# Optimization experiments

Hardware: AMD Instinct MI355X
Metric: run time of the kernel (lower is better)

The kernel has to match this reference:

```python
import math
import jax, jax.numpy as jnp
from jax import lax
import numpy as np

D_MODEL = 1024
BATCH = 8
SEQ = 4096
DEPTH = 4

GRID_W = 64
CTX_LEN = 256
EPS = 1e-6

MLA_HEADS = 4
MLA_Q_LORA = 256
MLA_KV_LORA = 128
MLA_NOPE = 128
MLA_ROPE = 64
MLA_V = 128
MLA_WIDTH = MLA_HEADS * MLA_V
MLA_SCALE = (MLA_NOPE + MLA_ROPE) ** -0.5
ROPE_BASE = 10000.0
Q_BLOCK = 128

CM_GROUPS = 4
CM_WIDTH = 256
CM_GROUP_DIM = CM_WIDTH // CM_GROUPS
CM_CHUNK = 128

SSD_WIDTH = 256
SSD_HEAD_DIM = 64
SSD_HEADS = SSD_WIDTH // SSD_HEAD_DIM
SSD_GROUPS = 2
SSD_STATE = 128
SSD_CONV = 3
SSD_CHUNK = 128
SSD_CONV_DIM = SSD_WIDTH + 2 * SSD_GROUPS * SSD_STATE

MIX_WIDTH = MLA_WIDTH + CM_WIDTH + SSD_WIDTH
D_FF = 4 * D_MODEL

IN_PARTS = [MLA_Q_LORA, MLA_KV_LORA, MLA_ROPE, 2 * CM_WIDTH, SSD_WIDTH, SSD_CONV_DIM, 2 * SSD_HEADS]
IN_WIDTH = sum(IN_PARTS)
IN_SPLIT_IDX = [int(i) for i in np.cumsum(IN_PARTS)[:-1]]


def rmsnorm(x, g):
    xf = x.astype(jnp.float32)
    y = xf * lax.rsqrt(jnp.mean(xf * xf, axis=-1, keepdims=True) + EPS)
    return (y * g.astype(jnp.float32)).astype(x.dtype)


def layernorm(x, g):
    xf = x.astype(jnp.float32)
    mu = jnp.mean(xf, axis=-1, keepdims=True)
    var = jnp.mean(jnp.square(xf - mu), axis=-1, keepdims=True)
    return ((xf - mu) * lax.rsqrt(var + EPS) * g.astype(jnp.float32)).astype(x.dtype)


def modulate(h, shift, scale):
    return h * (1 + scale) + shift


def split_projection(p):
    return jnp.split(p, IN_SPLIT_IDX, axis=-1)


def axial_rope_angles(n_tokens):
    rows_n = n_tokens // GRID_W
    row = jnp.repeat(jnp.arange(rows_n, dtype=jnp.float32), GRID_W)
    col = jnp.tile(jnp.arange(GRID_W, dtype=jnp.float32), rows_n)
    axis_dim = MLA_ROPE // 2
    inv_freq = ROPE_BASE ** (-jnp.arange(0, axis_dim, 2, dtype=jnp.float32) / axis_dim)
    return row[:, None] * inv_freq, col[:, None] * inv_freq


def rotate_half(x, ang):
    x1, x2 = jnp.split(x, 2, axis=-1)
    cos = jnp.cos(ang)[None, :, None, :].astype(x.dtype)
    sin = jnp.sin(ang)[None, :, None, :].astype(x.dtype)
    return jnp.concatenate([x1 * cos - x2 * sin, x1 * sin + x2 * cos], axis=-1)


def apply_axial_rope(x, ang_row, ang_col):
    xr, xc = jnp.split(x, 2, axis=-1)
    return jnp.concatenate([rotate_half(xr, ang_row), rotate_half(xc, ang_col)], axis=-1)


def mla_q(x_q, g_q, w_uq):
    b, l, _ = x_q.shape
    q = (rmsnorm(x_q, g_q) @ w_uq).reshape(b, l, MLA_HEADS, MLA_NOPE + MLA_ROPE)
    return q[..., :MLA_NOPE], q[..., MLA_NOPE:]


def mla_kv(x_kv, x_kr, g_kv, w_ukv):
    b, l, _ = x_kv.shape
    kv = (rmsnorm(x_kv, g_kv) @ w_ukv).reshape(b, l, MLA_HEADS, MLA_NOPE + MLA_V)
    return kv[..., :MLA_NOPE], x_kr[:, :, None, :], kv[..., MLA_NOPE:]


def join_heads(nope, rope):
    rope = jnp.broadcast_to(rope, nope.shape[:-1] + (MLA_ROPE,))
    return jnp.concatenate([nope, rope], axis=-1)


def softmax_attend(q, k, v):
    s = jnp.einsum('bqhd,bkhd->bhqk', q, k).astype(jnp.float32) * MLA_SCALE
    p = jax.nn.softmax(s, axis=-1).astype(v.dtype)
    return jnp.einsum('bhqk,bkhd->bqhd', p, v)


def blocked_attention(q, k, v):
    b, l, h, d = q.shape
    nb = l // Q_BLOCK
    qb = q.reshape(b, nb, Q_BLOCK, h, d).transpose(1, 0, 2, 3, 4)
    o = lax.map(lambda blk: softmax_attend(blk, k, v), qb)
    return o.transpose(1, 0, 2, 3, 4).reshape(b, l, h * v.shape[-1])


def chunk_token_mlp(x_cm, g_norm, w_s, b_s):
    b, l, _ = x_cm.shape
    u, v = jnp.split(jax.nn.gelu(x_cm), 2, axis=-1)
    v = layernorm(v, g_norm).reshape(b, l // CM_CHUNK, CM_CHUNK, CM_GROUPS, CM_GROUP_DIM)
    v = jnp.einsum('gts,bcsgd->bctgd', w_s, v) + b_s.T[:, :, None]
    return u * v.reshape(b, l, CM_WIDTH)


def depthwise_conv(x, w, bias):
    ch = x.shape[-1]
    y = lax.conv_general_dilated(x, w[:, None, :], window_strides=(1,),
                                 padding=[(SSD_CONV // 2, SSD_CONV // 2)],
                                 dimension_numbers=('NWC', 'WIO', 'NWC'),
                                 feature_group_count=ch)
    return y + bias


def segsum(a):
    t = a.shape[-1]
    x = jnp.broadcast_to(a[..., None], a.shape + (t,))
    x = jnp.where(jnp.tril(jnp.ones((t, t), dtype=bool), -1), x, 0.0)
    xs = jnp.cumsum(x, axis=-2)
    return jnp.where(jnp.tril(jnp.ones((t, t), dtype=bool), 0), xs, -jnp.inf)


def ssd_chunked_scan(x, a, bm, cm, init_state, want_y):
    b, l, h, p = x.shape
    nc = l // SSD_CHUNK
    x = x.reshape(b, nc, SSD_CHUNK, h, p)
    bm = bm.reshape(b, nc, SSD_CHUNK, h, -1)
    cm = cm.reshape(b, nc, SSD_CHUNK, h, -1)
    a = a.reshape(b, nc, SSD_CHUNK, h).transpose(0, 3, 1, 2)
    a_cum = jnp.cumsum(a, axis=-1)
    decay_to_end = jnp.exp(a_cum[..., -1:] - a_cum).transpose(0, 2, 3, 1)[..., None]
    chunk_states = jnp.einsum('bclhn,bclhp->bchpn', bm * decay_to_end, x)
    states = jnp.concatenate([init_state[:, None], chunk_states], axis=1)
    chunk_decay = jnp.exp(segsum(jnp.pad(a_cum[..., -1], ((0, 0), (0, 0), (1, 0)))))
    states = jnp.einsum('bhzc,bchpn->bzhpn', chunk_decay, states)
    final_state = states[:, -1]
    if not want_y:
        return None, final_state
    scores = jnp.einsum('bclhn,bcshn->bhcls', cm, bm) * jnp.exp(segsum(a))
    y_diag = jnp.einsum('bhcls,bcshp->bclhp', scores, x)
    decay_from_start = jnp.exp(a_cum).transpose(0, 2, 3, 1)[..., None]
    y_off = jnp.einsum('bclhn,bchpn->bclhp', cm * decay_from_start, states[:, :-1])
    return (y_diag + y_off).reshape(b, l, h, p), final_state


def flip_seq(t, rev):
    return jnp.flip(t, axis=1) if rev else t


def ssd_mixer(z, xbc, dt_raw, conv_w, conv_b, dt_bias, a_log, d_skip, g_norm, init_states, want_y):
    b, l, _ = xbc.shape
    f32 = jnp.float32
    xbc = jax.nn.silu(depthwise_conv(xbc, conv_w, conv_b)).astype(f32)
    xs, bm, cm = jnp.split(xbc, [SSD_WIDTH, SSD_WIDTH + SSD_GROUPS * SSD_STATE], axis=-1)
    xs = xs.reshape(b, l, SSD_HEADS, SSD_HEAD_DIM)
    rep = SSD_HEADS // SSD_GROUPS
    bm = jnp.repeat(bm.reshape(b, l, SSD_GROUPS, SSD_STATE), rep, axis=2)
    cm = jnp.repeat(cm.reshape(b, l, SSD_GROUPS, SSD_STATE), rep, axis=2)
    dt = jax.nn.softplus(dt_raw.astype(f32).reshape(b, l, 2, SSD_HEADS) + dt_bias.astype(f32))
    a = -jnp.exp(a_log.astype(f32))
    d = d_skip.astype(f32)
    ys, finals = [], []
    for direction in range(2):
        rev = direction == 1
        dt_d = flip_seq(dt[:, :, direction], rev)
        x_d = flip_seq(xs, rev)
        y_d, fin = ssd_chunked_scan(x_d * dt_d[..., None], dt_d * a[direction],
                                    flip_seq(bm, rev), flip_seq(cm, rev),
                                    init_states[direction].astype(f32), want_y)
        finals.append(fin)
        if want_y:
            ys.append(flip_seq(y_d, rev) + d[direction][:, None] * xs)
    final_states = jnp.stack(finals)
    if not want_y:
        return None, final_states
    y = (ys[0] + ys[1]).reshape(b, l, SSD_WIDTH).astype(z.dtype)
    return rmsnorm(y * jax.nn.silu(z), g_norm), final_states


def sq_relu_mlp(h, w1, w2):
    return jnp.square(jax.nn.relu(h @ w1)) @ w2


def setup_inputs(seed: int = 0) -> dict:
    key = jax.random.key(seed)
    ks = jax.random.split(key, 32)
    f32 = jnp.float32

    def nrm(k, shape, scale):
        return jax.random.normal(k, shape, f32) * scale

    def gain(k, shape):
        return 1.0 + 0.05 * jax.random.normal(k, shape, f32)

    dt0 = jnp.exp(jax.random.uniform(ks[20], (DEPTH, 2, SSD_HEADS), f32, math.log(1e-3), math.log(1e-1)))
    return {
        'x': nrm(ks[0], (BATCH, SEQ, D_MODEL), 1.0),
        'c': nrm(ks[1], (BATCH, D_MODEL), 1.0),
        'ctx': nrm(ks[2], (BATCH, CTX_LEN, D_MODEL), 1.0),
        'c_ctx': nrm(ks[3], (D_MODEL,), 1.0),
        'w_ada': nrm(ks[4], (DEPTH, D_MODEL, 6 * D_MODEL), 0.5 * D_MODEL ** -0.5),
        'b_ada': nrm(ks[5], (DEPTH, 6 * D_MODEL), 0.02),
        'g_pre_mix': gain(ks[6], (DEPTH, D_MODEL)),
        'g_post_mix': gain(ks[7], (DEPTH, D_MODEL)),
        'g_pre_ff': gain(ks[8], (DEPTH, D_MODEL)),
        'g_post_ff': gain(ks[9], (DEPTH, D_MODEL)),
        'w_in': nrm(ks[10], (DEPTH, D_MODEL, IN_WIDTH), D_MODEL ** -0.5),
        'g_q': gain(ks[11], (DEPTH, MLA_Q_LORA)),
        'w_uq': nrm(ks[12], (DEPTH, MLA_Q_LORA, MLA_HEADS * (MLA_NOPE + MLA_ROPE)), MLA_Q_LORA ** -0.5),
        'g_kv': gain(ks[13], (DEPTH, MLA_KV_LORA)),
        'w_ukv': nrm(ks[14], (DEPTH, MLA_KV_LORA, MLA_HEADS * (MLA_NOPE + MLA_V)), MLA_KV_LORA ** -0.5),
        'cm_norm_g': gain(ks[15], (DEPTH, CM_WIDTH)),
        'cm_w_s': nrm(ks[16], (DEPTH, CM_GROUPS, CM_CHUNK, CM_CHUNK), CM_CHUNK ** -0.5),
        'cm_b_s': 1.0 + nrm(ks[17], (DEPTH, CM_GROUPS, CM_CHUNK), 0.02),
        'ssd_conv_w': nrm(ks[18], (DEPTH, SSD_CONV, SSD_CONV_DIM), SSD_CONV ** -0.5),
        'ssd_conv_b': nrm(ks[19], (DEPTH, SSD_CONV_DIM), 0.02),
        'ssd_dt_bias': dt0 + jnp.log(-jnp.expm1(-dt0)),
        'ssd_a_log': jnp.log(jax.random.uniform(ks[21], (DEPTH, 2, SSD_HEADS), f32, 1.0, 16.0)),
        'ssd_d': gain(ks[22], (DEPTH, 2, SSD_HEADS)),
        'ssd_norm_g': gain(ks[23], (DEPTH, SSD_WIDTH)),
        'w_out': nrm(ks[24], (DEPTH, MIX_WIDTH, D_MODEL), MIX_WIDTH ** -0.5),
        'w_ff1': nrm(ks[25], (DEPTH, D_MODEL, D_FF), D_MODEL ** -0.5),
        'w_ff2': nrm(ks[26], (DEPTH, D_FF, D_MODEL), D_FF ** -0.5),
    }


def reference(x, c, ctx, c_ctx, w_ada, b_ada, g_pre_mix, g_post_mix, g_pre_ff, g_post_ff,
              w_in, g_q, w_uq, g_kv, w_ukv, cm_norm_g, cm_w_s, cm_b_s,
              ssd_conv_w, ssd_conv_b, ssd_dt_bias, ssd_a_log, ssd_d, ssd_norm_g,
              w_out, w_ff1, w_ff2):
    b, n_lat, _ = x.shape
    n_ctx = ctx.shape[1]
    ang_row, ang_col = axial_rope_angles(n_lat)
# ... rest of the reference not shown
```

## Files before the change

### kernel.hip

```cpp
#include <hip/hip_runtime.h>
#include <hip/hip_cooperative_groups.h>
#include <cstdio>
namespace cg = cooperative_groups;

#define DI __device__ __forceinline__
typedef unsigned short u16;
using bf16x8 = __attribute__((ext_vector_type(8))) short;
using s16x4 = __attribute__((ext_vector_type(4))) short;
using f32x16 = __attribute__((ext_vector_type(16))) float;
using u32x4 = __attribute__((ext_vector_type(4))) unsigned;
using u32x2 = __attribute__((ext_vector_type(2))) unsigned;
using f32x4 = __attribute__((ext_vector_type(4))) float;
typedef __bf16 bf2_t __attribute__((ext_vector_type(2)));
typedef float f2_t __attribute__((ext_vector_type(2)));
#define MFMA(a, b, c) __builtin_amdgcn_mfma_f32_32x32x16_bf16((a), (b), (c), 0, 0, 0)

constexpr int NB = 8, SEQ = 4096, CTX = 256, SP = 4352, T = NB * SP, D = 1024, DFF = 4096;
constexpr int NIN = 1992, NINP = 2048, NCH = 34, DEPTH = 4;
constexpr int NTHR = 512;
constexpr int VT = 256;
constexpr int VSMEM = 75 * 1024;
constexpr int SMEM_BYTES = 2 * VSMEM;
constexpr float EPS = 1e-6f;
constexpr int CNT_STRIDE = 160;

struct Params {
  const float *x, *c, *ctx, *c_ctx, *w_ada, *b_ada, *g_pre_mix, *g_post_mix, *g_pre_ff, *g_post_ff, *w_in, *g_q, *w_uq,
      *g_kv, *w_ukv, *cm_norm_g, *cm_w_s, *cm_b_s, *conv_w, *conv_b, *dt_bias, *a_log, *ssd_d, *ssd_norm_g, *w_out,
      *w_ff1, *w_ff2;
  float* out;
  u16 *wt_in, *wt_uq, *wt_ukv, *wt_out, *wt_ff1, *wt_ff2, *wsb;
  float *mod, *ropetab, *atot, *xctx;
  u16 *P, *Q, *Kn, *Kr, *Vt, *Hd;
  u16* Y;
  float* dtraw;
  u16* H;
  float* CS;
  u16* F;
  float* ytmp;
  int* cnt;
};

DI int ltid() { int t = threadIdx.x; asm volatile("" : "+v"(t)); return t; }
DI int lbid() { int t = blockIdx.x; asm volatile("" : "+s"(t)); return t; }
DI void st_wt(void* ptr, u32x4 v) { asm volatile("global_store_dwordx4 %0, %1, off sc0 sc1" ::"v"(ptr), "v"(v) : "memory"); }
DI int crow(int e, int h) { return (e & 3) + 8 * (e >> 2) + 4 * h; }
DI unsigned pack2(float a, float b) {
  f2_t v = {a, b};
  bf2_t r = __builtin_convertvector(v, bf2_t);
  return __builtin_bit_cast(unsigned, r);
}
DI u16 f2bf(float a) { return (u16)(pack2(a, 0.f) & 0xffffu); }
DI float bf2f(u16 v) { return __uint_as_float(((unsigned)v) << 16); }
DI float bflo(unsigned w) { return __uint_as_float(w << 16); }
DI float bfhi(unsigned w) { return __uint_as_float(w & 0xffff0000u); }
DI bf16x8 pack8(float a0, float a1, float a2, float a3, float a4, float a5, float a6, float a7) {
  u32x4 u;
  u.x = pack2(a0, a1); u.y = pack2(a2, a3); u.z = pack2(a4, a5); u.w = pack2(a6, a7);
  return __builtin_bit_cast(bf16x8, u);
}
DI float wave_sum(float v) {
#pragma unroll
  for (int o = 32; o > 0; o >>= 1) v += __shfl_xor(v, o);
  return v;
}
DI float silu_f(float y) { return y * __builtin_amdgcn_rcpf(1.f + __expf(-y)); }
DI float gelu_f(float x) {
  float u = 0.7978845608028654f * (x + 0.044715f * x * x * x);
  float t = 1.f - 2.f * __builtin_amdgcn_rcpf(1.f + __expf(2.f * u));
  return 0.5f * x * (1.f + t);
}
DI float softplus_f(float x) { return x > 20.f ? x : log1pf(__expf(x)); }
DI float uw(const u32x4& v, int i) {
  unsigned w = (i >> 1) == 0 ? v.x : (i >> 1) == 1 ? v.y : (i >> 1) == 2 ? v.z : v.w;
  return (i & 1) ? bfhi(w) : bflo(w);
}

template <bool HAS_T, class ElemF, class StoreF, class StoreTF, class UseTF>
DI void gemm_tile(const u16* __restrict__ A, int lda, const u16* __restrict__ Bt, int ldb, int K, int m0, int n0,
                  char* smem, ElemF elem, StoreF store, StoreTF storeT, UseTF useT) {
  constexpr int LS = 72;
  constexpr int STAGE = 2 * 256 * LS;
  u16* base = (u16*)smem;
  const int tid = ltid(), lane = tid & 63, wid = tid >> 6, wm = wid >> 2, wn = wid & 3, r = lane & 31, h = lane >> 5;
  f32x16 acc[4][2];
#pragma unroll
  for (int i = 0; i < 4; ++i)
#pragma unroll
    for (int j = 0; j < 2; ++j)
#pragma unroll
      for (int e = 0; e < 16; ++e) acc[i][j][e] = 0.f;
  u32x4 ra[4], rb[4];
  const int lrow = tid >> 3, lcp = (tid & 7) * 8;
  const u16* ga = A + (size_t)(m0 + lrow) * lda + lcp;
  const u16* gb = Bt + (size_t)(n0 + lrow) * ldb + lcp;
  const int wofs = lrow * LS + lcp;
  const int aofs = (wm * 128 + r) * LS + h * 8;
  const int bofs = 256 * LS + (wn * 64 + r) * LS + h * 8;
#define GLOAD(kt_)                                                           \
  _Pragma("unroll") for (int i = 0; i < 4; ++i) {                            \
    ra[i] = *(const u32x4*)(ga + (size_t)(64 * i) * lda + (kt_) * 64);       \
    rb[i] = *(const u32x4*)(gb + (size_t)(64 * i) * ldb + (kt_) * 64);       \
  }
#define SWRITE(st_)                                                          \
  _Pragma("unroll") for (int i = 0; i < 4; ++i) {                            \
    *(u32x4*)((st_) + wofs + 64 * i * LS) = ra[i];                           \
    *(u32x4*)((st_) + 256 * LS + wofs + 64 * i * LS) = rb[i];                \
  }
#define FREAD(dst_, st_, kk_)                                                                      \
  _Pragma("unroll") for (int i = 0; i < 4; ++i) af[dst_][i] = *(const bf16x8*)((st_) + aofs + i * 32 * LS + (kk_) * 16); \
  _Pragma("unroll") for (int j = 0; j < 2; ++j) bfr[dst_][j] = *(const bf16x8*)((st_) + bofs + j * 32 * LS + (kk_) * 16);
#define MMAS(src_)                                                           \
  _Pragma("unroll") for (int i = 0; i < 4; ++i)                              \
  _Pragma("unroll") for (int j = 0; j < 2; ++j) acc[i][j] = MFMA(bfr[src_][j], af[src_][i], acc[i][j]);
#define ILV()                                                                   \
  __builtin_amdgcn_sched_group_barrier(0x008, 2, 0);                            \
  __builtin_amdgcn_sched_group_barrier(0x100, 2, 0);                            \
  __builtin_amdgcn_sched_group_barrier(0x008, 2, 0);                            \
  __builtin_amdgcn_sched_group_barrier(0x100, 2, 0);                            \
  __builtin_amdgcn_sched_group_barrier(0x008, 2, 0);                            \
  __builtin_amdgcn_sched_group_barrier(0x100, 2, 0);                            \
  __builtin_amdgcn_sched_group_barrier(0x008, 2, 0);
  const int nk = K >> 6;
  bf16x8 af[2][4], bfr[2][2];
  GLOAD(0);
  __syncthreads();
  SWRITE(base);
  if (nk > 1) { GLOAD(1); }
  __syncthreads();
  FREAD(0, base, 0);
  for (int kt = 0; kt < nk; ++kt) {
    u16* cur = base + (kt & 1) * STAGE;
    u16* nxt = base + ((kt + 1) & 1) * STAGE;
    FREAD(1, cur, 1);
    if (kt + 1 < nk) { SWRITE(nxt); }
    MMAS(0);
#pragma unroll
    for (int z = 0; z < 7; ++z) {
      __builtin_amdgcn_sched_group_barrier(0x008, 1, 0);
      __builtin_amdgcn_sched_group_barrier(0x080, 2, 0);
    }
    __builtin_amdgcn_sched_group_barrier(0x008, 1, 0);
    __builtin_amdgcn_sched_barrier(0);
    if (kt + 2 < nk) { GLOAD(kt + 2); }
    FREAD(0, cur, 2);
    MMAS(1);
    ILV();
    __builtin_amdgcn_sched_barrier(0);
    FREAD(1, cur, 3);
    MMAS(0);
    ILV();
    __builtin_amdgcn_sched_barrier(0);
    __syncthreads();
    if (kt + 1 < nk) { FREAD(0, nxt, 0); }
    MMAS(1);
    ILV();
    __builtin_amdgcn_sched_barrier(0);
  }
#undef ILV
#undef GLOAD
#undef SWRITE
#undef FREAD
#undef MMAS
#pragma unroll
  for (int i = 0; i < 4; ++i)
#pragma unroll
    for (int j = 0; j < 2; ++j) elem(m0 + wm * 128 + i * 32, n0 + wn * 64 + j * 32, acc[i][j], r, h);
  u16* stg = base + wid * (128 * 72);
  if (HAS_T && useT(wn)) {
#pragma unroll
    for (int i = 0; i < 4; ++i)
#pragma unroll
      for (int j = 0; j < 2; ++j)
#pragma unroll
        for (int e = 0; e < 16; ++e) stg[(j * 32 + crow(e, h)) * 136 + i * 32 + r] = f2bf(acc[i][j][e]);
    __builtin_amdgcn_wave_barrier();
#pragma unroll 4
    for (int t = 0; t < 16; ++t) {
      const int id = lane + 64 * t, cl = id >> 4, cp = id & 15;
      u32x4 v = *(const u32x4*)(stg + cl * 136 + cp * 8);
      storeT(n0 + wn * 64 + cl, m0 + wm * 128 + cp * 8, v);
    }
  } else {
#pragma unroll
    for (int i = 0; i < 4; ++i)
#pragma unroll
      for (int j = 0; j < 2; ++j)
#pragma unroll
        for (int q4 = 0; q4 < 4; ++q4) {
          u32x2 w;
          w.x = pack2(acc[i][j][4 * q4], acc[i][j][4 * q4 + 1]);
          w.y = pack2(acc[i][j][4 * q4 + 2], acc[i][j][4 * q4 + 3]);
          *(u32x2*)(stg + (i * 32 + r) * 72 + j * 32 + 8 * q4 + 4 * h) = w;
        }
    __builtin_amdgcn_wave_barrier();
#pragma unroll 4
    for (int t = 0; t < 16; ++t) {
      const int id = lane + 64 * t, rl = id >> 3, cp = id & 7;
      u32x4 v = *(const u32x4*)(stg + rl * 72 + cp * 8);
      store(m0 + wm * 128 + rl, n0 + wn * 64 + cp * 8, v);
    }
  }
}

DI int xcd_tile(int it, int ntiles, int skip_tail = 0) {
  const int b = lbid(), g = gridDim.x;
  const int local = (b >> 3) + it * (g >> 3);
  const int per = ntiles >> 3;
  return local < per - skip_tail ? (b & 7) * per + local : -1;
}

DI void conv_tile(const float* __restrict__ src, int K, int N, u16* __restrict__ dst, const float* __restrict__ scale,
                  int tk, int tn, char* smem) {
  float* tile = (float*)smem;
  const int tid = ltid(), tx = tid & 63, ty = tid >> 6;
  const int k0 = tk * 64, n0 = tn * 64;
  __syncthreads();
#pragma unroll 4
  for (int i = 0; i < 8; ++i) {
    int kr = ty + 8 * i;
    float v = 0.f;
    if (n0 + tx < N) v = src[(size_t)(k0 + kr) * N + n0 + tx];
    if (scale) v *= scale[k0 + kr];
    tile[kr * 65 + tx] = v;
  }
  __syncthreads();
#pragma unroll 4
  for (int i = 0; i < 8; ++i) {
    int nr = ty + 8 * i;
    dst[(size_t)(n0 + nr) * K + k0 + tx] = f2bf(tile[tx * 65 + nr]);
  }
}

DI void convert_weights(const float* src, int K, int N, int Npad, u16* dst, const float* scale, char* smem) {
  const int tks = K / 64, tns = Npad / 64;
  for (int t = lbid(); t < tks * tns; t += gridDim.x) conv_tile(src, K, N, dst, scale, t / tns, t % tns, smem);
}

DI void prologue_phase(const Params& p, char* smem) {
  float* sc = (float*)smem;
  float* red = sc + 9 * 1024;
  const int tid = ltid();
  for (int i = tid; i < 9 * 1024; i += NTHR) {
    int j = i >> 10, k = i & 1023;
    float v = j < 8 ? p.c[j * 1024 + k] : p.c_ctx[k];
    sc[i] = v / (1.f + __expf(-v));
  }
  __syncthreads();
  for (int task = lbid(); task < DEPTH * 96; task += gridDim.x) {
    const int l = task / 96, n0 = (task % 96) * 64, nn = tid & 63, kq = tid >> 6;
    float acc[9];
#pragma unroll
    for (int j = 0; j < 9; ++j) acc[j] = 0.f;
    const float* w = p.w_ada + ((size_t)l * 1024 + kq * 128) * 6144 + n0 + nn;
    const float* scq = sc + kq * 128;
#pragma unroll 4
    for (int k = 0; k < 128; ++k) {
      float wv = w[(size_t)k * 6144];
#pragma unroll
      for (int j = 0; j < 9; ++j) acc[j] += scq[j * 1024 + k] * wv;
    }
#pragma unroll
    for (int j = 0; j < 9; ++j) red[(kq * 9 + j) * 64 + nn] = acc[j];
    __syncthreads();
    for (int idx = tid; idx < 576; idx += NTHR) {
      int j = idx >> 6, n2 = idx & 63;
      float s = p.b_ada[l * 6144 + n0 + n2];
#pragma unroll
      for (int q = 0; q < 8; ++q) s += red[(q * 9 + j) * 64 + n2];
      p.mod[(size_t)(l * 9 + j) * 6144 + n0 + n2] = s;
    }
    __syncthreads();
  }
  for (int i = lbid() * NTHR + tid; i < 4 * DEPTH * CNT_STRIDE + 64; i += gridDim.x * NTHR) p.cnt[i] = 0;
  if (lbid() == gridDim.x - 1) {
    for (int i = tid; i < 64 * 16; i += NTHR) {
      int pos = i >> 4, j = i & 15;
      float inv_freq = exp2f(-(float)(2 * j) / 32.f * 13.287712379549449f);
      float ang = (float)pos * inv_freq;
      float k = rintf(ang * 0.15915494309189535f);
      float red2 = fmaf(-k, 6.2831854820251465f, ang);
      red2 = fmaf(-k, -1.7484555314695172e-07f, red2);
      p.ropetab[2 * i] = __cosf(red2);
      p.ropetab[2 * i + 1] = __sinf(red2);
    }
  }
}

DI void ew_row(const Params& p, int layer, int kind, int row, int lane) {
  const bool has_branch = !(kind == 0 && layer == 0);
  const bool src_in = (layer == 0 && kind <= 1);
  const bool store_x = has_branch;
  const int blayer = (kind == 1) ? layer : (kind == 0 ? layer - 1 : DEPTH - 1);
  const float* gpost = (kind == 1) ? p.g_post_mix + blayer * D : p.g_post_ff + (blayer < 0 ? 0 : blayer) * D;
  const int gate_off = (kind == 1) ? 2 * D : 5 * D;
  const float* gpre = (kind == 0) ? p.g_pre_mix + layer * D : p.g_pre_ff + (kind == 1 ? layer : 0) * D;
  const int shift_off = (kind == 0) ? 0 : 3 * D, scale_off = (kind == 0) ? D : 4 * D;
  const float* xl = src_in ? p.x : p.out;
  const float* xc = src_in ? p.ctx : p.xctx;
    const int b = row / SP, s = row - b * SP;
    const bool lat = s < SEQ;
    if ((kind == 2 || (kind == 1 && layer == DEPTH - 1)) && !lat) return;
    const size_t xoff = lat ? ((size_t)(b * SEQ + s) * D) : ((size_t)(b * CTX + s - SEQ) * D);
    const unsigned long long msk = lat ? ~0ull : 0ull;
    const float* xs = (const float*)(((unsigned long long)xl & msk) | ((unsigned long long)xc & ~msk)) + xoff;
    float* xd = (float*)(((unsigned long long)p.out & msk) | ((unsigned long long)p.xctx & ~msk)) + xoff;
    const int mi = lat ? b : 8;
    f32x4 xv[4];
#pragma unroll
    for (int i = 0; i < 4; ++i) xv[i] = *(const f32x4*)(xs + lane * 4 + 256 * i);
    if (has_branch) {
      const float* modb = p.mod + (size_t)(blayer * 9 + mi) * 6144 + gate_off;
      f32x4 yv[4];
      const u16* ysrc = (kind == 1) ? p.Y : p.F;
      {
        u32x2 w0, w1, w2, w3;
        const u16* yp = ysrc + (size_t)row * D + lane * 4;
        asm volatile("global_load_dwordx2 %0, %1, off sc0 sc1" : "=v"(w0) : "v"(yp) : "memory");
        asm volatile("global_load_dwordx2 %0, %1, off offset:512 sc0 sc1" : "=v"(w1) : "v"(yp) : "memory");
        asm volatile("global_load_dwordx2 %0, %1, off offset:1024 sc0 sc1" : "=v"(w2) : "v"(yp) : "memory");
        asm volatile("global_load_dwordx2 %0, %1, off offset:1536 sc0 sc1" : "=v"(w3) : "v"(yp) : "memory");
        asm volatile("s_waitcnt vmcnt(0)" : "+v"(w0), "+v"(w1), "+v"(w2), "+v"(w3)::"memory");
        yv[0] = f32x4{bflo(w0.x), bfhi(w0.x), bflo(w0.y), bfhi(w0.y)};
        yv[1] = f32x4{bflo(w1.x), bfhi(w1.x), bflo(w1.y), bfhi(w1.y)};
        yv[2] = f32x4{bflo(w2.x), bfhi(w2.x), bflo(w2.y), bfhi(w2.y)};
        yv[3] = f32x4{bflo(w3.x), bfhi(w3.x), bflo(w3.y), bfhi(w3.y)};
      }
      float ss = 0.f;
#pragma unroll
      for (int i = 0; i < 4; ++i) ss += yv[i].x * yv[i].x + yv[i].y * yv[i].y + yv[i].z * yv[i].z + yv[i].w * yv[i].w;
      ss = wave_sum(ss);
      const float rstd = rsqrtf(ss * (1.f / D) + EPS);
#pragma unroll
      for (int i = 0; i < 4; ++i) {
        const int col = lane * 4 + 256 * i;
        f32x4 g = *(const f32x4*)(gpost + col);
        f32x4 gt = *(const f32x4*)(modb + col);
        xv[i].x += gt.x * (yv[i].x * rstd * g.x);
        xv[i].y += gt.y * (yv[i].y * rstd * g.y);
        xv[i].z += gt.z * (yv[i].z * rstd * g.z);
        xv[i].w += gt.w * (yv[i].w * rstd * g.w);
      }
      if (store_x) {
#pragma unroll
        for (int i = 0; i < 4; ++i) *(f32x4*)(xd + lane * 4 + 256 * i) = xv[i];
      }
    }
    if (kind != 2) {
      const float* modl = p.mod + (size_t)(layer * 9 + mi) * 6144;
      float ss = 0.f;
#pragma unroll
      for (int i = 0; i < 4; ++i) ss += xv[i].x * xv[i].x + xv[i].y * xv[i].y + xv[i].z * xv[i].z + xv[i].w * xv[i].w;
      ss = wave_sum(ss);
      const float rstd = rsqrtf(ss * (1.f / D) + EPS);
#pragma unroll
      for (int i = 0; i < 4; ++i) {
        const int col = lane * 4 + 256 * i;
        f32x4 g = *(const f32x4*)(gpre + col);
        f32x4 sh = *(const f32x4*)(modl + shift_off + col);
        f32x4 sc = *(const f32x4*)(modl + scale_off + col);
        float h0 = xv[i].x * rstd * g.x * (1.f + sc.x) + sh.x;
        float h1 = xv[i].y * rstd * g.y * (1.f + sc.y) + sh.y;
        float h2 = xv[i].z * rstd * g.z * (1.f + sc.z) + sh.z;
        float h3 = xv[i].w * rstd * g.w * (1.f + sc.w) + sh.w;
        u32x2 w;
        w.x = pack2(h0, h1);
        w.y = pack2(h2, h3);
        *(u32x2*)(p.H + (size_t)row * D + col) = w;
      }
    }
}

DI void ew_phase(const Params& p, int layer, int kind) {
  const int tid = ltid(), lane = tid & 63, wid = __builtin_amdgcn_readfirstlane(tid >> 6);
  for (int rg = lbid(); rg < T / 8; rg += gridDim.x) ew_row(p, layer, kind, rg * 8 + wid, lane);
}

DI void tile_done(int* cnt, int tm) {
  asm volatile("s_waitcnt vmcnt(0)" ::: "memory");
  __syncthreads();
  if (ltid() == 0) __hip_atomic_fetch_add(cnt + tm, 1, __ATOMIC_RELAXED, __HIP_MEMORY_SCOPE_AGENT);
}
template <class ConvF>
DI void ew_consume(const Params& p, int* cnt, int need, int layer, int kind, bool skip_ctx, int nconv, ConvF conv,
                   char* smem) {
  int* sh = (int*)(smem + SMEM_BYTES - 16);
  const int tid = ltid(), lane = tid & 63, wid = __builtin_amdgcn_readfirstlane(tid >> 6);
  for (;;) {
    __syncthreads();
    if (tid == 0) *sh = __hip_atomic_fetch_add(cnt + 136, 1, __ATOMIC_RELAXED, __HIP_MEMORY_SCOPE_AGENT);
    __syncthreads();
    const int q = *sh;
    if (q >= nconv + 544) break;
    if (q < nconv) { conv(q); continue; }
    const int c = q - nconv, mseq = c >> 2, j = mseq >> 3, bb = mseq & 7, tm = bb * 17 + j;
    if (skip_ctx && j == 16) continue;
    if (tid == 0) {
      while (__hip_atomic_load(cnt + tm, __ATOMIC_RELAXED, __HIP_MEMORY_SCOPE_AGENT) < need) __builtin_amdgcn_s_sleep(4);
    }
    __syncthreads();
    const int row0 = tm * 256 + (c & 3) * 64 + wid * 8;
#pragma unroll 1
    for (int i = 0; i < 8; ++i) ew_row(p, layer, kind, row0 + i, lane);
  }
}

DI void row_rstd(const u16* __restrict__ base, int ld, int ncols, int m0, float* rs) {
  const int tid = ltid(), row = tid >> 1, half = tid & 1;
  const int per = ncols / 2;
  const u16* ptr = base + (size_t)(m0 + row) * ld + half * per;
  float ss = 0.f;
  for (int i = 0; i < per; i += 8) {
    u32x4 v = *(const u32x4*)(ptr + i);
#pragma unroll
    for (int e = 0; e < 8; ++e) {
      float f = uw(v, e);
      ss += f * f;
    }
  }
  ss += __shfl_xor(ss, 1);
  if (half == 0) rs[row] = rsqrtf(ss / (float)ncols + EPS);
}

DI void qkv_tasks(const Params& p, char* smem, int qb, int qe, int kb_, int ke, int stp) {
  float* rs = (float*)(smem + 2 * 2 * 256 * 72 * 2);
  const int MT = T / 256;
  auto noT = [](int, int, u32x4) {};
// ... 522 lines not shown
      ls += pv;
      st[kb][e] = pv;
    }
  l_run = l_run * alpha + ls;
  if (__builtin_amdgcn_ballot_w64(alpha != 1.f) != 0ull) {
#pragma unroll
    for (int i = 0; i < 4; ++i)
#pragma unroll
      for (int e = 0; e < 16; ++e) o[i][e] *= alpha;
  }
#pragma unroll
  for (int ks = 0; ks < 4; ++ks) {
    const int kb = ks >> 1, s2 = ks & 1;
    pf[ks] = pack8(st[kb][8 * s2], st[kb][8 * s2 + 1], st[kb][8 * s2 + 2], st[kb][8 * s2 + 3], st[kb][8 * s2 + 4],
                   st[kb][8 * s2 + 5], st[kb][8 * s2 + 6], st[kb][8 * s2 + 7]);
  }
}
DI void attn_pv(const u16* Vs, const bf16x8 (&pf)[4], f32x16 (&o)[4], int r, int h) {
#pragma unroll
  for (int ks = 0; ks < 4; ++ks) {
#pragma unroll
    for (int db = 0; db < 4; ++db) {
      bf16x8 a = *(const bf16x8*)(Vs + (db * 32 + r) * 72 + ks * 16 + 8 * h);
      o[db] = MFMA(a, pf[ks], o[db]);
    }
  }
}

DI void attn_tasks(const Params& p, char* smem) {
  u16* Ks0 = (u16*)smem;
  u16* Vs0 = Ks0 + 2 * 64 * 200;
  const int tid = ltid(), lane = tid & 63, wid = __builtin_amdgcn_readfirstlane(tid >> 6), r = lane & 31, h = lane >> 5;
  u16* qs = Vs0 + 2 * 128 * 72 + wid * ((12 - QREG) * 512) + lane * 8;
  const float sc = 0.07216878364870322f * 1.4426950408889634f;
  for (int task = lbid(); task < NB * 4 * 17; task += gridDim.x) {
    int b, hd, qt;
    if (task < 512) {
      qt = task & 15; hd = (task >> 4) & 3; b = task >> 6;
    } else {
      const int t2 = task - 512;
      qt = 16; hd = t2 & 3; b = t2 >> 2;
    }
    const int koff = (qt < 16) ? 0 : SEQ;
    const int nkt = ((qt < 16) ? SP : CTX) / 64;
    const int qrow = b * SP + qt * 256 + wid * 32 + r;
    bf16x8 qf[QREG];
#pragma unroll
    for (int kk = 0; kk < QREG; ++kk) qf[kk] = *(const bf16x8*)(p.Q + (size_t)qrow * 768 + hd * 192 + kk * 16 + h * 8);
#pragma unroll
    for (int kk = QREG; kk < 12; ++kk)
      *(bf16x8*)(qs + (kk - QREG) * 512) = *(const bf16x8*)(p.Q + (size_t)qrow * 768 + hd * 192 + kk * 16 + h * 8);
    f32x16 o[4];
#pragma unroll
    for (int i = 0; i < 4; ++i)
#pragma unroll
      for (int e = 0; e < 16; ++e) o[i][e] = 0.f;
    float m_run = -1e30f, l_run = 0.f;
    u32x4 kn[2], kr[1], vv[2];
    const u16* knb = p.Kn + ((size_t)(b * SP + koff) + (tid >> 4)) * 512 + hd * 128 + (tid & 15) * 8;
    const u16* krb = p.Kr + ((size_t)(b * SP + koff) + (tid >> 3)) * 64 + (tid & 7) * 8;
    const u16* vb = p.Vt + ((size_t)(b * 4 + hd) * 128 + (tid >> 3)) * SP + koff + (tid & 7) * 8;
#define ALOAD(ko_)                                                                               \
  {                                                                                              \
    _Pragma("unroll") for (int i = 0; i < 2; ++i) kn[i] = *(const u32x4*)(knb + ((ko_) + 32 * i) * 512); \
    kr[0] = *(const u32x4*)(krb + (ko_) * 64);                                                   \
    _Pragma("unroll") for (int i = 0; i < 2; ++i) vv[i] = *(const u32x4*)(vb + (size_t)(64 * i) * SP + (ko_)); \
  }
#define AWRITE(buf_)                                                                             \
  {                                                                                              \
    u16* Kw = Ks0 + (buf_) * (64 * 200);                                                         \
    u16* Vw = Vs0 + (buf_) * (128 * 72);                                                         \
    _Pragma("unroll") for (int i = 0; i < 2; ++i) *(u32x4*)(Kw + ((tid >> 4) + 32 * i) * 200 + (tid & 15) * 8) = kn[i]; \
    *(u32x4*)(Kw + (tid >> 3) * 200 + 128 + (tid & 7) * 8) = kr[0];                              \
    _Pragma("unroll") for (int i = 0; i < 2; ++i) {                                              \
      u16* dst = Vw + ((tid >> 3) + 64 * i) * 72 + ((tid & 7) >> 1) * 16 + ((tid & 7) & 1) * 4;  \
      *(u32x2*)dst = u32x2{vv[i].x, vv[i].y};                                                    \
      *(u32x2*)(dst + 8) = u32x2{vv[i].z, vv[i].w};                                              \
    }                                                                                            \
  }
    ALOAD((size_t)0);
    AWRITE(0);
    ALOAD((size_t)64);
    for (int kt = 0; kt < nkt; ++kt) {
      __syncthreads();
      if (kt + 1 < nkt) AWRITE((kt + 1) & 1);
      {
        const size_t ko = (size_t)(kt + 2 < nkt ? kt + 2 : nkt - 1) * 64;
        ALOAD(ko);
      }
      __builtin_amdgcn_sched_barrier(0);
      f32x16 st[2];
      bf16x8 pf[4];
      attn_qk(Ks0 + (kt & 1) * (64 * 200), qf, qs, st, r, h);
      attn_softmax(st, o, pf, m_run, l_run, sc);
      attn_pv(Vs0 + (kt & 1) * (128 * 72), pf, o, r, h);
    }
#undef ALOAD
#undef AWRITE
    const float ltot = l_run + __shfl_xor(l_run, 32);
    const float inv = 1.f / ltot;
    u16* orow = p.H + (size_t)qrow * D + hd * 128;
#pragma unroll
    for (int db = 0; db < 4; ++db)
#pragma unroll
      for (int q4 = 0; q4 < 4; ++q4) {
        u32x2 w;
        w.x = pack2(o[db][4 * q4] * inv, o[db][4 * q4 + 1] * inv);
        w.y = pack2(o[db][4 * q4 + 2] * inv, o[db][4 * q4 + 3] * inv);
        *(u32x2*)(orow + db * 32 + 8 * q4 + 4 * h) = w;
      }
  }
}

constexpr int NPHASE = 2 + DEPTH * 6;

DI void conv_item_ffn(const Params& p, int layer, int q, char* smem) {
#pragma unroll 1
  for (int u = 0; u < 8; ++u) {
    const int tile = q * 8 + u;
    if (tile < 1024) conv_tile(p.w_ff1 + (size_t)layer * D * DFF, D, DFF, p.wt_ff1, nullptr, tile >> 6, tile & 63, smem);
    else conv_tile(p.w_ff2 + (size_t)layer * DFF * D, DFF, D, p.wt_ff2, nullptr, (tile - 1024) >> 4, (tile - 1024) & 15, smem);
  }
}
DI void conv_item_mix(const Params& p, int layer, int q, char* smem) {
#pragma unroll 1
  for (int u = 0; u < 8; ++u) {
    int tile = q * 8 + u;
    if (tile < 512) { conv_tile(p.w_in + (size_t)layer * D * NIN, D, NIN, p.wt_in, nullptr, tile >> 5, tile & 31, smem); continue; }
    tile -= 512;
    if (tile < 48) { conv_tile(p.w_uq + (size_t)layer * 256 * 768, 256, 768, p.wt_uq, p.g_q + layer * 256, tile / 12, tile % 12, smem); continue; }
    tile -= 48;
    if (tile < 32) { conv_tile(p.w_ukv + (size_t)layer * 128 * 1024, 128, 1024, p.wt_ukv, p.g_kv + layer * 128, tile >> 4, tile & 15, smem); continue; }
    tile -= 32;
    if (tile < 256) { conv_tile(p.w_out + (size_t)layer * D * D, D, D, p.wt_out, nullptr, tile >> 4, tile & 15, smem); continue; }
    tile -= 256;
    for (int i = ltid(); i < 4096; i += NTHR) p.wsb[tile * 4096 + i] = f2bf(p.cm_w_s[(size_t)layer * 65536 + tile * 4096 + i]);
  }
}

DI void run_phase(const Params& p, int ph, char* smem) {
  if (ph == 0) { prologue_phase(p, smem); return; }
  const int MT = T / 256;
  auto noT = [](int, int, u32x4) {};
  auto neverT = [](int) { return false; };
  if (ph == 1) {
    ew_phase(p, 0, 0);
    for (int q = lbid(); q < 108; q += gridDim.x) conv_item_mix(p, 0, q, smem);
    return;
  }
  const int layer = (ph - 2) / 6, sub = (ph - 2) % 6;
  const bool last = layer == DEPTH - 1;
  switch (sub) {
    case 0: {
      for (int it = 0;; ++it) {
        const int t = xcd_tile(it, MT * 8);
        if (t < 0) break;
        const int tm = t >> 3, tn = t & 7;
        gemm_tile<false>(
            p.H, D, p.wt_in, D, D, tm * 256, tn * 256, smem,
            [&](int mb, int nb, f32x16& acc, int r, int h) {
              if (nb == 1984) {
                f32x4 v = {acc[0], acc[1], acc[2], acc[3]};
                *(f32x4*)(p.dtraw + (size_t)(mb + r) * 8 + 4 * h) = v;
              }
            },
            [&](int row, int col, u32x4 v) { *(u32x4*)(p.P + (size_t)row * NINP + col) = v; }, noT, neverT);
      }
    } break;
    case 1: {
      int* wq = p.cnt + (2 * DEPTH + layer) * CNT_STRIDE;
      int* sh = (int*)(smem + SMEM_BYTES - 16);
      for (;;) {
        __syncthreads();
        if (ltid() == 0) *sh = __hip_atomic_fetch_add(wq, 1, __ATOMIC_RELAXED, __HIP_MEMORY_SCOPE_AGENT);
        __syncthreads();
        const int q = *sh;
        if (q >= 544 + 136 + 408 + 544) break;
        if (q < 544) ssd_s1_tasks(p, layer, smem, 2 * q, 2 * q + 1, 2);
        else if (q < 680) cm_tasks(p, layer, smem, 2 * (q - 544), 2 * (q - 544) + 1, 2);
        else if (q < 1088) qkv_tasks(p, smem, q - 680, q - 679, 0, 0, 1);
        else qkv_tasks(p, smem, 0, 0, q - 1088, q - 1087, 1);
      }
    } break;
    case 2: ssd_scan_phase(p); break;
    case 3: {
      attn_tasks(p, smem);
      ssd_s3_tasks(p, layer, smem);
    } break;
    case 4: {
      int* cnt = p.cnt + (2 * layer) * CNT_STRIDE;
      for (int it = 0;; ++it) {
        const int t = xcd_tile(it, MT * 4, last ? 4 : 0);
        if (t < 0) break;
        const int tm = t >> 2, tn = t & 3;
        gemm_tile<false>(
            p.H, D, p.wt_out, D, D, tm * 256, tn * 256, smem, [](int, int, f32x16&, int, int) {},
            [&](int row, int col, u32x4 v) { st_wt(p.Y + (size_t)row * D + col, v); }, noT, neverT);
        tile_done(cnt, tm);
      }
      ew_consume(p, cnt, 4, layer, 1, last, 256, [&](int q) { conv_item_ffn(p, layer, q, smem); }, smem);
    } break;
    case 5: {
      int* cnt1 = p.cnt + (3 * DEPTH + layer) * CNT_STRIDE;
      for (int it = 0;; ++it) {
        const int t = xcd_tile(it, MT * 16, last ? 16 : 0);
        if (t < 0) break;
        const int tm = t >> 4, tn = t & 15;
        gemm_tile<false>(
            p.H, D, p.wt_ff1, D, D, tm * 256, tn * 256, smem,
            [](int, int, f32x16& acc, int, int) {
#pragma unroll
              for (int e = 0; e < 16; ++e) {
                float v = fmaxf(acc[e], 0.f);
                acc[e] = v * v;
              }
            },
            [&](int row, int col, u32x4 v) { st_wt(p.Hd + (size_t)row * DFF + col, v); }, noT, neverT);
        tile_done(cnt1, tm);
      }
      int* cnt = p.cnt + (2 * layer + 1) * CNT_STRIDE;
      for (int it = 0;; ++it) {
        const int t = xcd_tile(it, MT * 4, last ? 4 : 0);
        if (t < 0) break;
        const int tm = t >> 2, tn = t & 3;
        if (ltid() == 0) {
          while (__hip_atomic_load(cnt1 + tm, __ATOMIC_RELAXED, __HIP_MEMORY_SCOPE_AGENT) < 16) __builtin_amdgcn_s_sleep(4);
      __builtin_amdgcn_fence(__ATOMIC_ACQUIRE, "agent");
        }
        __syncthreads();
        gemm_tile<false>(
            p.Hd, DFF, p.wt_ff2, DFF, DFF, tm * 256, tn * 256, smem, [](int, int, f32x16&, int, int) {},
            [&](int row, int col, u32x4 v) { st_wt(p.F + (size_t)row * D + col, v); }, noT, neverT);
        tile_done(cnt, tm);
      }
      if (last) ew_consume(p, cnt, 4, DEPTH, 2, true, 0, [](int) {}, smem);
      else ew_consume(p, cnt, 4, layer + 1, 0, false, 108, [&](int q) { conv_item_mix(p, layer + 1, q, smem); }, smem);
    } break;
  }
}

__global__ void __launch_bounds__(NTHR, 2) mega_kernel(Params p, int ph_begin, int ph_end) {
  extern __shared__ __attribute__((aligned(16))) char smem[];
  cg::grid_group grid = cg::this_grid();
  for (int ph = ph_begin; ph < ph_end; ++ph) {
    run_phase(p, ph, smem);
    if (ph + 1 < ph_end) {
      if (ph == 0) {
        grid.sync();
      } else {
        __syncthreads();
        if (threadIdx.x == 0) {
          int* bar = p.cnt + 4 * DEPTH * CNT_STRIDE + ph;
          __hip_atomic_fetch_add(bar, 1, __ATOMIC_RELEASE, __HIP_MEMORY_SCOPE_AGENT);
          while (__hip_atomic_load(bar, __ATOMIC_RELAXED, __HIP_MEMORY_SCOPE_AGENT) < (int)gridDim.x) __builtin_amdgcn_s_sleep(1);
      __builtin_amdgcn_fence(__ATOMIC_ACQUIRE, "agent");
        }
        __syncthreads();
      }
    }
  }
}

extern "C" void kernel_launch(void* const* d_in, const int* in_sizes, int n_in, void* d_out, int out_size, void* d_ws,
                              size_t ws_size, hipStream_t stream) {
  Params p{};
  const float* const* in = (const float* const*)d_in;
  p.x = in[0]; p.c = in[1]; p.ctx = in[2]; p.c_ctx = in[3]; p.w_ada = in[4]; p.b_ada = in[5];
  p.g_pre_mix = in[6]; p.g_post_mix = in[7]; p.g_pre_ff = in[8]; p.g_post_ff = in[9]; p.w_in = in[10];
  p.g_q = in[11]; p.w_uq = in[12]; p.g_kv = in[13]; p.w_ukv = in[14]; p.cm_norm_g = in[15]; p.cm_w_s = in[16];
  p.cm_b_s = in[17]; p.conv_w = in[18]; p.conv_b = in[19]; p.dt_bias = in[20]; p.a_log = in[21]; p.ssd_d = in[22];
  p.ssd_norm_g = in[23]; p.w_out = in[24]; p.w_ff1 = in[25]; p.w_ff2 = in[26];
  p.out = (float*)d_out;
  char* ws = (char*)d_ws;
  size_t off = 0;
  auto take = [&](size_t bytes) { char* q = ws + off; off += (bytes + 255) & ~(size_t)255; return q; };
  p.wt_in = (u16*)take((size_t)NINP * D * 2);
  p.wt_uq = (u16*)take((size_t)768 * 256 * 2);
  p.wt_ukv = (u16*)take((size_t)1024 * 128 * 2);
  p.wt_out = (u16*)take((size_t)D * D * 2);
  p.wt_ff1 = (u16*)take((size_t)DFF * D * 2);
  p.wt_ff2 = (u16*)take((size_t)D * DFF * 2);
  p.wsb = (u16*)take((size_t)4 * 128 * 128 * 2);
  p.mod = (float*)take((size_t)DEPTH * 9 * 6144 * 4);
  p.ropetab = (float*)take((size_t)64 * 16 * 2 * 4);
  p.atot = (float*)take((size_t)NB * NCH * 2 * 4 * 4);
  p.xctx = (float*)take((size_t)NB * CTX * D * 4);
  char* r1 = take((size_t)T * DFF * 2);
  p.Hd = (u16*)r1;
  p.Y = (u16*)r1;
  {
    size_t o2 = 0;
    p.P = (u16*)(r1 + o2); o2 += (size_t)T * NINP * 2;
    p.Q = (u16*)(r1 + o2); o2 += (size_t)T * 768 * 2;
    p.Kn = (u16*)(r1 + o2); o2 += (size_t)T * 512 * 2;
    p.Kr = (u16*)(r1 + o2); o2 += (size_t)T * 64 * 2;
    p.Vt = (u16*)(r1 + o2); o2 += (size_t)NB * 4 * 128 * SP * 2;
    p.dtraw = (float*)(r1 + o2); o2 += (size_t)T * 8 * 4;
  }
  p.H = (u16*)take((size_t)T * D * 2);
  p.CS = (float*)take((size_t)NB * NCH * 2 * 4 * 8192 * 4);
  p.F = (u16*)p.CS;
  p.ytmp = (float*)take((size_t)T * 256 * 4);
  p.cnt = (int*)take((size_t)(4 * DEPTH * CNT_STRIDE + 64) * 4);
  if (off > ws_size) {
    fprintf(stderr, "workspace too small: need %zu have %zu\n", off, ws_size);
    return;
  }
  static int grid_blocks = 0;
  if (!grid_blocks) {
    int dev = 0, cus = 0, per_cu = 0;
    hipGetDevice(&dev);
    hipDeviceGetAttribute(&cus, hipDeviceAttributeMultiprocessorCount, dev);
    hipFuncSetAttribute((const void*)mega_kernel, hipFuncAttributeMaxDynamicSharedMemorySize, SMEM_BYTES);
    hipOccupancyMaxActiveBlocksPerMultiprocessor(&per_cu, mega_kernel, NTHR, SMEM_BYTES);
    if (per_cu < 1) per_cu = 1;
    if (per_cu > 1) per_cu = 1;
    grid_blocks = cus * per_cu;
  }
  int pb = 0, pe = NPHASE;
  void* args[] = {&p, &pb, &pe};
  hipError_t e = hipLaunchCooperativeKernel((void*)mega_kernel, dim3(grid_blocks), dim3(NTHR), args, SMEM_BYTES, stream);
  if (e != hipSuccess) fprintf(stderr, "cooperative launch failed: %s (grid %d)\n", hipGetErrorString(e), grid_blocks);
}
```

Before: 8.303 ms.

## Replace grid barrier between input projection and mixer tasks with per-row-tile counters

Fuses the input-projection GEMM phase with the following SSD/chunk-MLP/QKV task phase by removing the grid-wide barrier. Each finished GEMM row-tile bumps a counter, and each consumer task waits only on the row tiles it reads, including the neighbouring tile for SSD chunks that need conv halo. The SSD task order is remapped so that early queue items depend on early tiles. This is meant to cut barrier idle time and overlap the GEMM tail with consumer work, at the cost of spin-waiting and write-through stores.

Measured after the change: 8.258 ms. Within noise of the previous version (-0.5%).

```diff
diff --git a/kernel.hip b/kernel.hip
--- a/kernel.hip
+++ b/kernel.hip
@@ -44,6 +44,7 @@
 DI int ltid() { int t = threadIdx.x; asm volatile("" : "+v"(t)); return t; }
 DI int lbid() { int t = blockIdx.x; asm volatile("" : "+s"(t)); return t; }
 DI void st_wt(void* ptr, u32x4 v) { asm volatile("global_store_dwordx4 %0, %1, off sc0 sc1" ::"v"(ptr), "v"(v) : "memory"); }
+DI void st_wt16f(float* ptr, f32x4 v) { asm volatile("global_store_dwordx4 %0, %1, off sc0 sc1" ::"v"(ptr), "v"(v) : "memory"); }
 DI int crow(int e, int h) { return (e & 3) + 8 * (e >> 2) + 4 * h; }
 DI unsigned pack2(float a, float b) {
   f2_t v = {a, b};
@@ -272,7 +273,7 @@
     }
     __syncthreads();
   }
-  for (int i = lbid() * NTHR + tid; i < 4 * DEPTH * CNT_STRIDE + 64; i += gridDim.x * NTHR) p.cnt[i] = 0;
+  for (int i = lbid() * NTHR + tid; i < 5 * DEPTH * CNT_STRIDE + 64; i += gridDim.x * NTHR) p.cnt[i] = 0;
   if (lbid() == gridDim.x - 1) {
     for (int i = tid; i < 64 * 16; i += NTHR) {
       int pos = i >> 4, j = i & 15;
@@ -1101,6 +1102,7 @@
   const bool last = layer == DEPTH - 1;
   switch (sub) {
     case 0: {
+      int* cntP = p.cnt + (4 * DEPTH + layer) * CNT_STRIDE;
       for (int it = 0;; ++it) {
         const int t = xcd_tile(it, MT * 8);
         if (t < 0) break;
@@ -1110,13 +1112,12 @@
             [&](int mb, int nb, f32x16& acc, int r, int h) {
               if (nb == 1984) {
                 f32x4 v = {acc[0], acc[1], acc[2], acc[3]};
-                *(f32x4*)(p.dtraw + (size_t)(mb + r) * 8 + 4 * h) = v;
+                st_wt16f(p.dtraw + (size_t)(mb + r) * 8 + 4 * h, v);
               }
             },
-            [&](int row, int col, u32x4 v) { *(u32x4*)(p.P + (size_t)row * NINP + col) = v; }, noT, neverT);
-      }
-    } break;
-    case 1: {
+            [&](int row, int col, u32x4 v) { st_wt(p.P + (size_t)row * NINP + col, v); }, noT, neverT);
+        tile_done(cntP, tm);
+      }
       int* wq = p.cnt + (2 * DEPTH + layer) * CNT_STRIDE;
       int* sh = (int*)(smem + SMEM_BYTES - 16);
       for (;;) {
@@ -1125,12 +1126,32 @@
         __syncthreads();
         const int q = *sh;
         if (q >= 544 + 136 + 408 + 544) break;
-        if (q < 544) ssd_s1_tasks(p, layer, smem, 2 * q, 2 * q + 1, 2);
+        int tmA, tmB, s1t0 = 0;
+        if (q < 544) {
+          int bb, c, hp;
+          if (q < 512) { bb = q >> 6; c = (q & 63) >> 1; hp = q & 1; }
+          else { const int i2 = q - 512; bb = i2 >> 2; c = 32 + ((i2 >> 1) & 1); hp = i2 & 1; }
+          s1t0 = (bb * NCH + c) * 4 + hp * 2;
+          tmA = bb * 17 + (c >> 1);
+          tmB = tmA;
+          if ((c & 1) && c != 31 && c != 33) tmB = tmA + 1;
+          if (!(c & 1) && c != 0 && c != 32) tmB = tmA - 1;
+        } else if (q < 680) { tmA = tmB = q - 544; }
+        else if (q < 1088) { tmA = tmB = (q - 680) / 3; }
+        else { tmA = tmB = (q - 1088) >> 2; }
+        if (ltid() == 0) {
+          while (__hip_atomic_load(cntP + tmA, __ATOMIC_RELAXED, __HIP_MEMORY_SCOPE_AGENT) < 8) __builtin_amdgcn_s_sleep(4);
+          while (__hip_atomic_load(cntP + tmB, __ATOMIC_RELAXED, __HIP_MEMORY_SCOPE_AGENT) < 8) __builtin_amdgcn_s_sleep(4);
+          __builtin_amdgcn_fence(__ATOMIC_ACQUIRE, "agent");
+        }
+        __syncthreads();
+        if (q < 544) ssd_s1_tasks(p, layer, smem, s1t0, s1t0 + 1, 2);
         else if (q < 680) cm_tasks(p, layer, smem, 2 * (q - 544), 2 * (q - 544) + 1, 2);
         else if (q < 1088) qkv_tasks(p, smem, q - 680, q - 679, 0, 0, 1);
         else qkv_tasks(p, smem, 0, 0, q - 1088, q - 1087, 1);
       }
     } break;
+    case 1: break;
     case 2: ssd_scan_phase(p); break;
     case 3: {
       attn_tasks(p, smem);
@@ -1192,6 +1213,7 @@
   extern __shared__ __attribute__((aligned(16))) char smem[];
   cg::grid_group grid = cg::this_grid();
   for (int ph = ph_begin; ph < ph_end; ++ph) {
+    if (ph >= 2 && (ph - 2) % 6 == 1) continue;
     run_phase(p, ph, smem);
     if (ph + 1 < ph_end) {
       if (ph == 0) {
@@ -1199,7 +1221,7 @@
       } else {
         __syncthreads();
         if (threadIdx.x == 0) {
-          int* bar = p.cnt + 4 * DEPTH * CNT_STRIDE + ph;
+          int* bar = p.cnt + 5 * DEPTH * CNT_STRIDE + ph;
           __hip_atomic_fetch_add(bar, 1, __ATOMIC_RELEASE, __HIP_MEMORY_SCOPE_AGENT);
           while (__hip_atomic_load(bar, __ATOMIC_RELAXED, __HIP_MEMORY_SCOPE_AGENT) < (int)gridDim.x) __builtin_amdgcn_s_sleep(1);
       __builtin_amdgcn_fence(__ATOMIC_ACQUIRE, "agent");
@@ -1250,7 +1272,7 @@
   p.CS = (float*)take((size_t)NB * NCH * 2 * 4 * 8192 * 4);
   p.F = (u16*)p.CS;
   p.ytmp = (float*)take((size_t)T * 256 * 4);
-  p.cnt = (int*)take((size_t)(4 * DEPTH * CNT_STRIDE + 64) * 4);
+  p.cnt = (int*)take((size_t)(5 * DEPTH * CNT_STRIDE + 64) * 4);
   if (off > ws_size) {
     fprintf(stderr, "workspace too small: need %zu have %zu\n", off, ws_size);
     return;
```
